# Performance work log

Measured on AMD Instinct MI355X. Metric: run time of the kernel, lower is better.

## Reference

```python
import jax, jax.numpy as jnp
from jax import lax

D_MODEL = 2048
BATCH = 4
SEQ = 4096
DEPTH = 4
DEC_BATCH = 16
DEC_SEQ = 64
PAST_LEN = 1024

CHUNK = 64
N_A_LAYERS = DEPTH // 2
N_B_LAYERS = DEPTH - N_A_LAYERS
GLA_HEADS = 4
GLA_DK = D_MODEL // 2 // GLA_HEADS
GLA_DV = D_MODEL // GLA_HEADS
GLA_RANK = 16
GLA_TAU = 16.0
GLA_QK = GLA_HEADS * GLA_DK
GLA_VR = GLA_HEADS * GLA_DV
GLA_IN = 2 * GLA_QK + 2 * GLA_VR + GLA_RANK
ATT_HEADS = 16
ATT_KV_HEADS = 4
ATT_DH = D_MODEL // ATT_HEADS
ATT_GROUP = ATT_HEADS // ATT_KV_HEADS
LEFT_CHUNKS = 8
ATT_WINDOW = LEFT_CHUNKS * CHUNK
ATT_BAND = ATT_WINDOW + CHUNK
MAX_REL = 256
N_REL = 2 * MAX_REL + 1
D_FF = 5632
CONV_W = 3
EPS = 1e-6


def _rms_norm(x, g):
    xf = x.astype(jnp.float32)
    y = xf * lax.rsqrt(jnp.mean(xf * xf, axis=-1, keepdims=True) + EPS)
    return (y * g.astype(jnp.float32)).astype(x.dtype)


def _gla_scan(q, k, v, gk, s0):
    B, T, H, DK = q.shape
    DV = v.shape[-1]
    n = -(-T // CHUNK)
    pad = n * CHUNK - T

    def blocks(a):
        a = jnp.pad(a.astype(jnp.float32), ((0, 0), (0, pad), (0, 0), (0, 0)))
        return jnp.moveaxis(a.reshape(B, n, CHUNK, H, a.shape[-1]), 1, 0)

    tri = jnp.tril(jnp.ones((CHUNK, CHUNK), bool))[None, :, :, None, None]

    def step(S, blk):
        qc, kc, vc, gc = blk
        b = jnp.cumsum(gc, axis=1)
        decay = jnp.exp(jnp.where(tri, b[:, :, None] - b[:, None, :], -jnp.inf))
        att = jnp.einsum('bthk,bshk,btshk->bhts', qc, kc, decay)
        o = (jnp.einsum('bhts,bshv->bthv', att, vc)
             + jnp.einsum('bthk,bhkv->bthv', qc * jnp.exp(b), S))
        b_end = b[:, -1]
        S = (jnp.exp(b_end)[..., None] * S
             + jnp.einsum('bshk,bshv->bhkv', kc * jnp.exp(b_end[:, None] - b), vc))
        return S, o

    S, o = lax.scan(step, s0.astype(jnp.float32), (blocks(q), blocks(k), blocks(v), blocks(gk)))
    o = jnp.moveaxis(o, 0, 1).reshape(B, n * CHUNK, H, DV)[:, :T]
    return o.astype(v.dtype), S.astype(s0.dtype)


def _gla_mixer(h, s0, w_in, w_gate, b_gate, head_norm, w_o):
    B, T, _ = h.shape
    proj = h @ w_in
    q, k, v, r, g_low = jnp.split(
        proj, [GLA_QK, 2 * GLA_QK, 2 * GLA_QK + GLA_VR, 2 * GLA_QK + 2 * GLA_VR], axis=-1)
    q = q.reshape(B, T, GLA_HEADS, GLA_DK) * (GLA_DK ** -0.5)
    k = k.reshape(B, T, GLA_HEADS, GLA_DK)
    v = v.reshape(B, T, GLA_HEADS, GLA_DV)
    gk = jax.nn.log_sigmoid((g_low @ w_gate + b_gate).astype(jnp.float32)) / GLA_TAU
    gk = gk.reshape(B, T, GLA_HEADS, GLA_DK)
    o, s_new = _gla_scan(q, k, v, gk, s0)
    o = _rms_norm(o, head_norm).reshape(B, T, GLA_VR) * jax.nn.silu(r)
    return o @ w_o, s_new


def _attend(q, k, v, q_pos, k_pos, k_valid, rel_bias):
    B, Tq = q.shape[:2]
    Tk = k.shape[1]
    qg = q.reshape(B, Tq, ATT_KV_HEADS, ATT_GROUP, ATT_DH)
    s = jnp.einsum('bqngd,bknd->bngqk', qg, k).astype(jnp.float32) * (ATT_DH ** -0.5)
    rel = jnp.clip(q_pos[:, None] - k_pos[None, :], -MAX_REL, MAX_REL) + MAX_REL
    bias = rel_bias[:, rel].astype(jnp.float32).reshape(ATT_KV_HEADS, ATT_GROUP, Tq, Tk)
    s = jnp.where(k_valid[None, None, None, None, :], s + bias[None], -jnp.inf)
    p = jax.nn.softmax(s, axis=-1)
    o = jnp.einsum('bngqk,bknd->bqngd', p.astype(v.dtype), v)
    return o.reshape(B, Tq, ATT_HEADS, ATT_DH)


def _band_attention_prompt(q, k, v, rel_bias):
    B, S = q.shape[:2]
    n = S // CHUNK
    kp = jnp.pad(k, ((0, 0), (ATT_WINDOW, 0), (0, 0), (0, 0)))
    vp = jnp.pad(v, ((0, 0), (ATT_WINDOW, 0), (0, 0), (0, 0)))
    qb = jnp.moveaxis(q.reshape(B, n, CHUNK, ATT_HEADS, ATT_DH), 1, 0)

    def one(args):
        c, qc = args
        start = c * CHUNK
        kb = lax.dynamic_slice_in_dim(kp, start, ATT_BAND, axis=1)
        vb = lax.dynamic_slice_in_dim(vp, start, ATT_BAND, axis=1)
        q_pos = start + jnp.arange(CHUNK)
        k_pos = start - ATT_WINDOW + jnp.arange(ATT_BAND)
        return _attend(qc, kb, vb, q_pos, k_pos, k_pos >= 0, rel_bias)

    o = lax.map(one, (jnp.arange(n), qb))
    return jnp.moveaxis(o, 0, 1).reshape(B, S, ATT_HEADS, ATT_DH)


def _band_attention_step(q, k_new, v_new, k_cache, v_cache, rel_bias):
    T = q.shape[1]
    W = k_cache.shape[1]
    k = jnp.concatenate([k_cache.astype(k_new.dtype), k_new], axis=1)
    v = jnp.concatenate([v_cache.astype(v_new.dtype), v_new], axis=1)
    q_pos = PAST_LEN + jnp.arange(T)
    k_pos = jnp.concatenate([PAST_LEN - W + jnp.arange(W), PAST_LEN + jnp.arange(T)])
    return _attend(q, k, v, q_pos, k_pos, k_pos >= 0, rel_bias)


def _conv_ffn(h, prev, w_up, conv_w, conv_b, w_down):
    T = h.shape[1]
    gate, val = jnp.split(h @ w_up, 2, axis=-1)
    ext = jnp.concatenate([prev.astype(gate.dtype), gate], axis=1)
    conv = conv_b
    for j in range(CONV_W):
        conv = conv + conv_w[j] * ext[:, j:j + T]
    return (jax.nn.silu(conv) * val) @ w_down, ext[:, T:]


def _trunk(x, gla_s0, conv_s0, k_cache, v_cache, norm_gains, gla_w_in, gla_w_gate,
           gla_b_gate, gla_head_norm, gla_w_o, kv_norm, att_w_kv, att_w_q, att_rel_bias,
           att_w_o, ffn_w_up, ffn_conv_w, ffn_conv_b, ffn_w_down):
    prompt = k_cache is None
    B, T, _ = x.shape
    gla_new, conv_new = [], []
    k_sh = v_sh = None
    for l in range(DEPTH):
        g = norm_gains[l]
        if l == N_A_LAYERS:
            kv = _rms_norm(x, kv_norm) @ att_w_kv
            k_sh, v_sh = jnp.split(kv, 2, axis=-1)
            k_sh = k_sh.reshape(B, T, ATT_KV_HEADS, ATT_DH)
            v_sh = v_sh.reshape(B, T, ATT_KV_HEADS, ATT_DH)
        h = _rms_norm(x, g[0])
        if l < N_A_LAYERS:
            m, s = _gla_mixer(h, gla_s0[l], gla_w_in[l], gla_w_gate[l], gla_b_gate[l],
                              gla_head_norm[l], gla_w_o[l])
            gla_new.append(s)
        else:
            j = l - N_A_LAYERS
            q = (h @ att_w_q[j]).reshape(B, T, ATT_HEADS, ATT_DH)
            if prompt:
                o = _band_attention_prompt(q, k_sh, v_sh, att_rel_bias[j])
            else:
                o = _band_attention_step(q, k_sh, v_sh, k_cache, v_cache, att_rel_bias[j])
            m = o.reshape(B, T, ATT_HEADS * ATT_DH) @ att_w_o[j]
        x = x + _rms_norm(m, g[1])
        f, c = _conv_ffn(_rms_norm(x, g[2]), conv_s0[l], ffn_w_up[l], ffn_conv_w[l],
                         ffn_conv_b[l], ffn_w_down[l])
        conv_new.append(c)
        x = x + _rms_norm(f, g[3])
    if prompt:
        keep = min(ATT_WINDOW, T)
        k_rows, v_rows = k_sh[:, T - keep:], v_sh[:, T - keep:]
    else:
        k_rows, v_rows = k_sh, v_sh
    return x, jnp.stack(gla_new), jnp.stack(conv_new), k_rows, v_rows


def setup_inputs(seed: int = 0) -> dict:
    key = jax.random.key(seed)
    ks = jax.random.split(key, 24)
    f32 = jnp.float32

    def nrm(k, shape, scale):
        return jax.random.normal(k, shape, f32) * scale

    kv_win = min(ATT_WINDOW, PAST_LEN)
    return {
        "x_prompt": nrm(ks[0], (BATCH, SEQ, D_MODEL), 1.0),
        "x_sample": nrm(ks[1], (DEC_BATCH, DEC_SEQ, D_MODEL), 1.0),
        "state_gla": nrm(ks[2], (N_A_LAYERS, DEC_BATCH, GLA_HEADS, GLA_DK, GLA_DV), 1.0),
        "state_ffn_conv": nrm(ks[3], (DEPTH, DEC_BATCH, CONV_W - 1, D_FF), 1.0),
        "cache_k": nrm(ks[4], (DEC_BATCH, kv_win, ATT_KV_HEADS, ATT_DH), 1.0),
        "cache_v": nrm(ks[5], (DEC_BATCH, kv_win, ATT_KV_HEADS, ATT_DH), 1.0),
        "norm_gains": 1.0 + nrm(ks[6], (DEPTH, 4, D_MODEL), 0.05),
        "gla_w_in": nrm(ks[7], (N_A_LAYERS, D_MODEL, GLA_IN), D_MODEL ** -0.5),
        "gla_w_gate": nrm(ks[8], (N_A_LAYERS, GLA_RANK, GLA_QK), GLA_RANK ** -0.5),
        "gla_b_gate": nrm(ks[9], (N_A_LAYERS, GLA_QK), 0.1),
        "gla_head_norm": 1.0 + nrm(ks[10], (N_A_LAYERS, GLA_DV), 0.05),
        "gla_w_o": nrm(ks[11], (N_A_LAYERS, GLA_VR, D_MODEL), GLA_VR ** -0.5),
        "kv_norm": 1.0 + nrm(ks[12], (D_MODEL,), 0.05),
        "att_w_kv": nrm(ks[13], (D_MODEL, 2 * ATT_KV_HEADS * ATT_DH), D_MODEL ** -0.5),
        "att_w_q": nrm(ks[14], (N_B_LAYERS, D_MODEL, ATT_HEADS * ATT_DH), D_MODEL ** -0.5),
        "att_rel_bias": nrm(ks[15], (N_B_LAYERS, ATT_HEADS, N_REL), 0.1),
        "att_w_o": nrm(ks[16], (N_B_LAYERS, ATT_HEADS * ATT_DH, D_MODEL), (ATT_HEADS * ATT_DH) ** -0.5),
        "ffn_w_up": nrm(ks[17], (DEPTH, D_MODEL, 2 * D_FF), D_MODEL ** -0.5),
        "ffn_conv_w": nrm(ks[18], (DEPTH, CONV_W, D_FF), CONV_W ** -0.5),
        "ffn_conv_b": nrm(ks[19], (DEPTH, D_FF), 0.02),
        "ffn_w_down": nrm(ks[20], (DEPTH, D_FF, D_MODEL), D_FF ** -0.5),
    }


def reference(x_prompt, x_sample, state_gla, state_ffn_conv, cache_k, cache_v, norm_gains,
              gla_w_in, gla_w_gate, gla_b_gate, gla_head_norm, gla_w_o, kv_norm, att_w_kv,
              att_w_q, att_rel_bias, att_w_o, ffn_w_up, ffn_conv_w, ffn_conv_b, ffn_w_down):
    B = x_prompt.shape[0]
    gla_zero = jnp.zeros((N_A_LAYERS, B, GLA_HEADS, GLA_DK, GLA_DV), x_prompt.dtype)
    conv_zero = jnp.zeros((DEPTH, B, CONV_W - 1, D_FF), x_prompt.dtype)
    y_prompt, gla_p, conv_p, k_p, v_p = _trunk(
        x_prompt, gla_zero, conv_zero, None, None, norm_gains, gla_w_in, gla_w_gate,
        gla_b_gate, gla_head_norm, gla_w_o, kv_norm, att_w_kv, att_w_q, att_rel_bias,
        att_w_o, ffn_w_up, ffn_conv_w, ffn_conv_b, ffn_w_down)
    y_sample, gla_s, conv_s, k_s, v_s = _trunk(
        x_sample, state_gla, state_ffn_conv, cache_k, cache_v, norm_gains, gla_w_in,
        gla_w_gate, gla_b_gate, gla_head_norm, gla_w_o, kv_norm, att_w_kv, att_w_q,
        att_rel_bias, att_w_o, ffn_w_up, ffn_conv_w, ffn_conv_b, ffn_w_down)
    return (y_prompt, y_sample, gla_p, gla_s, conv_p, conv_s, k_p, v_p, k_s, v_s)
```

## Files before the change

kernel.hip:

```cpp
#include <hip/hip_runtime.h>
#include <hip/hip_cooperative_groups.h>
#include <cstdio>
#include <cstdint>
#define LAS __attribute__((address_space(3)))
__device__ __forceinline__ int opq_tid() { int t = threadIdx.x; asm volatile("" : "+v"(t)); return t; }
namespace pg8 {
#define PG8_LAS __attribute__((address_space(3)))
typedef unsigned short bf16_t;
typedef short bf16x8 __attribute__((ext_vector_type(8)));
typedef float f32x4 __attribute__((ext_vector_type(4)));
typedef unsigned u32x4 __attribute__((ext_vector_type(4)));
constexpr int BM = 256, BK = 64, HALF = 128, HTB = HALF * BK * 2  , STAGE_BYTES = 8 * HTB, NXCD = 8, WGM = 8;

__host__ __device__ __forceinline__ int lds_byte(int r, int c) { const int st = (r >> 4) * 2 + (c >> 5), rr = r & 15, cc = c & 31, ob = rr * 64 + cc * 2; return st * 1024 + (ob ^ (((ob >> 9) & 1) << 5)); }
__host__ __device__ __forceinline__ void stage_rc(int b, int& R, int& C) { const int st = b / 1024, sb = b % 1024, swz = sb ^ (((sb >> 9) & 1) << 5); R = (st >> 1) * 16 + swz / 64; C = (st & 1) * 32 + (swz % 64) / 2; }
__host__ __device__ __forceinline__ int perm32(int rho) { const int n = rho >> 4, i = rho & 15; return 8 * (i >> 2) + 4 * n + (i & 3); }

struct Unit { int pm, pn, ks, nt; };
struct Gemm { const bf16_t* A; const bf16_t* Bt; int M, N, K; };

struct StaticOrder {
    int nM, nN, nwg, G, c;
    __host__ __device__ void init(int M, int N, int G_, int c_) { nM = M / BM; nN = N / BM; nwg = nM * nN; G = G_; c = c_; }
    __host__ __device__ bool next(int i, Unit& u) const {
        const long L = (long)i * G + c; if (L >= nwg) return false;
        int wgid = (int)L; { const int q = nwg / NXCD, r = nwg % NXCD, xcd = wgid % NXCD, off = wgid / NXCD; wgid = (xcd < r ? xcd * (q + 1) : r * (q + 1) + (xcd - r) * q) + off; }
        const int nig = WGM * nN, gid = wgid / nig, fm = gid * WGM, gsz = (nM - fm) < WGM ? (nM - fm) : WGM;
        u.pm = fm + ((wgid % nig) % gsz); u.pn = (wgid % nig) / gsz; u.ks = 0; u.nt = 0; return true;
    }
    __device__ __forceinline__ void a_ready(const Unit&) const {}
    __device__ __forceinline__ void done(const Unit&) const {}
};
struct TailSplitOrder {
    int nMf, nMt, nN, nfull, S, ntk, G, c;
    __host__ __device__ void init(int nMf_, int nMt_, int N, int S_, int K, int G_, int c_) { nMf = nMf_; nMt = nMt_; nN = N / BM; nfull = nMf * nN; S = S_; ntk = K / BK / S_; G = G_; c = c_; }
    __host__ __device__ bool next(int i, Unit& u) const {
        const long L = (long)i * G + c;
        const bool full = L < nfull;
        const int r = (int)(L - nfull);
        if (!full && r >= nMt * nN * S) return false;
        int wgid = full ? (int)L : 0; { const int q = nfull / NXCD, rr = nfull % NXCD, xcd = wgid % NXCD, off = wgid / NXCD; wgid = (xcd < rr ? xcd * (q + 1) : rr * (q + 1) + (xcd - rr) * q) + off; }
        const int nig = WGM * nN, gid = wgid / nig, fm = gid * WGM, gsz = (nMf - fm) < WGM ? (nMf - fm) : WGM;
        const int fpm = fm + ((wgid % nig) % gsz), fpn = (wgid % nig) / gsz;
        const int rc = full ? 0 : r, tile = rc / S;
        const int pm_ = full ? fpm : nMf + tile % nMt, pn_ = full ? fpn : tile / nMt, ks_ = full ? 0 : rc % S, nt_ = full ? 0 : ntk;
        u.pm = pm_; u.pn = pn_; u.ks = ks_; u.nt = nt_; return true;
    }
    __device__ __forceinline__ void a_ready(const Unit&) const {}
    __device__ __forceinline__ void done(const Unit&) const {}
};
typedef unsigned u32x2v __attribute__((ext_vector_type(2)));
typedef float f32x2c_t __attribute__((ext_vector_type(2))); typedef __bf16 bf16x2c_t __attribute__((ext_vector_type(2)));
__device__ __forceinline__ unsigned cvt_pk_bf16(float lo, float hi) { f32x2c_t v = {lo, hi}; bf16x2c_t b = __builtin_convertvector(v, bf16x2c_t); return __builtin_bit_cast(unsigned, b); }

struct EpiGen {
    static constexpr bool PERM = true, AFTER_DRAIN = false;
    bf16_t* O; int ldc; int kvq; bf16_t* KVP; bf16_t* KVS; float* okp; float* ovp; float* oks; float* ovs; const float* rs;
    __device__ __forceinline__ void operator()(const f32x4 (&acc)[2][2][4][2], const Unit& u, int wr, int wc, int fr, int fq) const {
        const int row0 = u.pm * BM + wr * 64 + fr;
        if (!kvq || u.pn >= 4) {
            const int col0 = u.pn * BM - (kvq ? 1024 : 0) + wc * 32 + 8 * fq;
#pragma unroll
            for (int ai = 0; ai < 2; ++ai)
#pragma unroll
                for (int m = 0; m < 4; ++m) { bf16_t* rowp = O + (size_t)(row0 + ai * HALF + m * 16) * ldc + col0; const float rr = rs[row0 + ai * HALF + m * 16];
#pragma unroll
                    for (int bj = 0; bj < 2; ++bj) { const f32x4 v0 = acc[ai][bj][m][0] * rr, v1 = acc[ai][bj][m][1] * rr;
                        u32x4 w; w.x = cvt_pk_bf16(v0[0], v0[1]); w.y = cvt_pk_bf16(v0[2], v0[3]); w.z = cvt_pk_bf16(v1[0], v1[1]); w.w = cvt_pk_bf16(v1[2], v1[3]);
                        *(u32x4*)(rowp + bj * HALF) = w; } }
        } else {
            const int col0 = u.pn * BM + wc * 32 + 8 * fq;
            const bool isv = col0 >= 512; const int oc = isv ? col0 - 512 : col0;
#pragma unroll
            for (int ai = 0; ai < 2; ++ai)
#pragma unroll
                for (int m = 0; m < 4; ++m) {
                    const int r = row0 + ai * HALF + m * 16; const float rr = rs[r];
                    bf16_t* rowp; float* fo = nullptr;
                    if (r < 16384) { rowp = KVP + (size_t)r * 1024 + col0; const int t = r & 4095;
                        if (t >= 3584) fo = (isv ? ovp : okp) + ((size_t)(r >> 12) * 512 + (t - 3584)) * 512 + oc; }
                    else { const int rs = r - 16384, b = rs >> 6, t = rs & 63; rowp = KVS + ((size_t)b * 576 + 512 + t) * 1024 + col0; fo = (isv ? ovs : oks) + (size_t)rs * 512 + oc; }
#pragma unroll
                    for (int bj = 0; bj < 2; ++bj) { const f32x4 v0 = acc[ai][bj][m][0] * rr, v1 = acc[ai][bj][m][1] * rr;
                        u32x4 w; w.x = cvt_pk_bf16(v0[0], v0[1]); w.y = cvt_pk_bf16(v0[2], v0[3]); w.z = cvt_pk_bf16(v1[0], v1[1]); w.w = cvt_pk_bf16(v1[2], v1[3]);
                        *(u32x4*)(rowp + bj * HALF) = w;
                        if (fo) { *(f32x4*)(fo + bj * HALF) = v0; *(f32x4*)(fo + bj * HALF + 4) = v1; } } }
        }
    }
};
struct EpiF32 {
    static constexpr bool PERM = false, AFTER_DRAIN = false;
    bf16_t* O; int ldc; float* P; int prow0; size_t pstride;
    __device__ __forceinline__ void operator()(const f32x4 (&acc)[2][2][4][2], const Unit& u, int wr, int wc, int fr, int fq) const {
        const int row0 = u.pm * BM + wr * 64 + fr, col0 = u.pn * BM + wc * 32 + 4 * fq;
        if (u.nt) {
            float* base = P + (size_t)u.ks * pstride - (size_t)prow0 * ldc;
#pragma unroll
            for (int ai = 0; ai < 2; ++ai)
#pragma unroll
                for (int m = 0; m < 4; ++m) { float* rowp = base + (size_t)(row0 + ai * HALF + m * 16) * ldc + col0;
#pragma unroll
                    for (int bj = 0; bj < 2; ++bj)
#pragma unroll
                        for (int n = 0; n < 2; ++n) *(f32x4*)(rowp + bj * HALF + n * 16) = acc[ai][bj][m][n]; }
        } else {
#pragma unroll
            for (int ai = 0; ai < 2; ++ai)
#pragma unroll
                for (int m = 0; m < 4; ++m) { bf16_t* rowp = O + (size_t)(row0 + ai * HALF + m * 16) * ldc + col0;
#pragma unroll
                    for (int bj = 0; bj < 2; ++bj)
#pragma unroll
                        for (int n = 0; n < 2; ++n) { const f32x4 v = acc[ai][bj][m][n]; u32x2v w; w.x = cvt_pk_bf16(v[0], v[1]); w.y = cvt_pk_bf16(v[2], v[3]); *(u32x2v*)(rowp + bj * HALF + n * 16) = w; } }
        }
    }
};

struct EpiUp {
    static constexpr bool PERM = true, AFTER_DRAIN = false;
    bf16_t* HF; const float* cw; const float* cb; float* GT; float* GH; float* VH; const float* rs;
    __device__ __forceinline__ void operator()(const f32x4 (&acc)[2][2][4][2], const Unit& u, int wr, int wc, int fr, int fq) const {
        const int lane = fr | (fq << 4);
        const int src1 = (lane & 48) | ((fr + 15) & 15), src2 = (lane & 48) | ((fr + 14) & 15);
        const int jb = 128 * u.pn + 32 * wc + 8 * fq;
#pragma unroll
        for (int n = 0; n < 2; ++n) {
            const int j0 = jb + 4 * n;
            const f32x4 w0 = *(const f32x4*)(cw + j0), w1 = *(const f32x4*)(cw + 5632 + j0), w2 = *(const f32x4*)(cw + 2 * 5632 + j0), bb = *(const f32x4*)(cb + j0);
#pragma unroll
            for (int ai = 0; ai < 2; ++ai) {
                f32x4 p1 = (f32x4){0.f, 0.f, 0.f, 0.f}, p2 = p1;
#pragma unroll
                for (int m = 0; m < 4; ++m) {
                    const float rr = rs[u.pm * BM + ai * HALF + wr * 64 + m * 16 + fr];
                    const f32x4 G = acc[ai][0][m][n] * rr, V = acc[ai][1][m][n] * rr;
                    f32x4 r1, r2;
#pragma unroll
                    for (int e = 0; e < 4; ++e) { r1[e] = __shfl(G[e], src1); r2[e] = __shfl(G[e], src2); }
                    const f32x4 g1 = fr >= 1 ? r1 : p1, g2 = fr >= 2 ? r2 : p2;
                    const f32x4 c = bb + w0 * g2 + w1 * g1 + w2 * G;
                    f32x4 h;
#pragma unroll
                    for (int e = 0; e < 4; ++e) h[e] = c[e] * __builtin_amdgcn_rcpf(1.f + __expf(-c[e])) * V[e];
                    const int row = u.pm * BM + ai * HALF + wr * 64 + m * 16 + fr;
                    if (m == 0 && fr < 2) { const size_t o = ((size_t)(row >> 6) * 2 + fr) * 5632 + j0; *(f32x4*)(GH + o) = G; *(f32x4*)(VH + o) = V; }
                    else { u32x2v w; w.x = cvt_pk_bf16(h[0], h[1]); w.y = cvt_pk_bf16(h[2], h[3]); *(u32x2v*)(HF + (size_t)row * 5632 + j0) = w; }
                    if (m == 3 && fr >= 14) { const size_t o = ((size_t)(row >> 6) * 2 + (fr - 14)) * 5632 + j0; *(f32x4*)(GT + o) = G; }
                    p1 = r1; p2 = r2;
                }
            }
        }
    }
};
template <class Epi, class Sched, bool ALIGN_EPI = false, bool SP2 = false>
__device__ __forceinline__ void gemm_phase(PG8_LAS unsigned char* lds, const Gemm g, const Sched& S, const Epi& E) {
    const int tid = opq_tid(), wid = __builtin_amdgcn_readfirstlane(tid >> 6), lane = tid & 63, wr = wid >> 2, wc = wid & 3, fr = lane & 15, fq = lane >> 4;
    const int K = g.K, nt = K / BK;
    unsigned voffA[2], voffB[2];
#pragma unroll
    for (int i = 0; i < 2; ++i) { int R, C; stage_rc(tid * 16 + i * 8192, R, C); const int Rb = Epi::PERM ? ((R & ~31) + perm32(R & 31)) : R;
        voffA[i] = (unsigned)(R * K + C) * 2u; voffB[i] = (unsigned)(Rb * K + C) * 2u; }
    const size_t kstep = (size_t)(BK * 2);
    const size_t hstep = (size_t)HALF * K * 2;
    const size_t tstep = 2 * hstep;
    const unsigned ldsw = (unsigned)wid * 1024u;
    const int aoff = lds_byte(wr * 64 + fr, fq * 8), boff = lds_byte(wc * 32 + fr, fq * 8);
#define PG8_SA(b, h) (((b) * 2 + (h)) * HTB)
#define PG8_SB(b, h) ((4 + (b) * 2 + (h)) * HTB)
#define PG8_STAGE(bufoff, gbase, voff) do { _Pragma("unroll") for (int _i = 0; _i < 2; ++_i) \
        __builtin_amdgcn_global_load_lds((const unsigned*)((const char*)(gbase) + (voff)[_i]), (PG8_LAS unsigned*)(lds + (bufoff) + ldsw + _i * 8192), 16, 0, 0); } while (0)
#define PG8_LDA(dst, b, h) do { _Pragma("unroll") for (int m = 0; m < 4; ++m) _Pragma("unroll") for (int k = 0; k < 2; ++k) dst[m][k] = *(const PG8_LAS bf16x8*)(lds + PG8_SA(b, h) + aoff + m * 2048 + k * 1024); } while (0)
#define PG8_LDB(dst, b, h) do { _Pragma("unroll") for (int n = 0; n < 2; ++n) _Pragma("unroll") for (int k = 0; k < 2; ++k) dst[n][k] = *(const PG8_LAS bf16x8*)(lds + PG8_SB(b, h) + boff + n * 2048 + k * 1024); } while (0)
#define PG8_MMA(ai, bj, At, Bt) do { __builtin_amdgcn_s_setprio(1); _Pragma("unroll") for (int m = 0; m < 4; ++m) _Pragma("unroll") for (int n = 0; n < 2; ++n) _Pragma("unroll") for (int k = 0; k < 2; ++k) \
        acc[ai][bj][m][n] = __builtin_amdgcn_mfma_f32_16x16x32_bf16(Bt[n][k], At[m][k], acc[ai][bj][m][n], 0, 0, 0); __builtin_amdgcn_s_setprio(0); } while (0)
#define PG8_WAIT_V(n) asm volatile("s_waitcnt vmcnt(" #n ")" ::: "memory")
#define PG8_WAIT_L(n) asm volatile("s_waitcnt lgkmcnt(" #n ")" ::: "memory")
#define PG8_BAR __builtin_amdgcn_s_barrier()
#define PG8_SCHED __builtin_amdgcn_sched_barrier(0)
    Unit cur, nxt; int ui = 0;
    if (!S.next(0, cur)) return;
    f32x4 acc[2][2][4][2];
#pragma unroll
    for (int a = 0; a < 2; ++a)
#pragma unroll
        for (int b = 0; b < 2; ++b)
#pragma unroll
            for (int m = 0; m < 4; ++m)
#pragma unroll
                for (int n = 0; n < 2; ++n) acc[a][b][m][n] = (f32x4){0.f, 0.f, 0.f, 0.f};
    bf16x8 At[4][2], B0[2][2], B1[2][2];
    const char* cA = (const char*)g.A + (size_t)cur.pm * tstep + (size_t)cur.ks * cur.nt * (BK * 2); const char* cB = (const char*)g.Bt + (size_t)cur.pn * tstep + (size_t)cur.ks * cur.nt * (BK * 2);
    S.a_ready(cur);
    if constexpr (SP2) {
        PG8_STAGE(PG8_SB(0, 0), cB, voffB); PG8_STAGE(PG8_SB(0, 1), cB + hstep, voffB); PG8_STAGE(PG8_SA(0, 0), cA, voffA); PG8_STAGE(PG8_SA(0, 1), cA + hstep, voffA);
        if (wr == 1) PG8_BAR;
        PG8_WAIT_V(2); PG8_BAR;
        PG8_STAGE(PG8_SB(1, 0), cB + kstep, voffB); PG8_STAGE(PG8_SA(1, 0), cA + kstep, voffA); PG8_STAGE(PG8_SB(1, 1), cB + hstep + kstep, voffB);
        PG8_WAIT_V(6); PG8_BAR;
    } else {
        PG8_STAGE(PG8_SB(0, 0), cB, voffB); PG8_STAGE(PG8_SA(0, 0), cA, voffA); PG8_STAGE(PG8_SB(0, 1), cB + hstep, voffB); PG8_STAGE(PG8_SA(0, 1), cA + hstep, voffA);
        if (wr == 1) PG8_BAR;
        PG8_WAIT_V(4); PG8_BAR;
        PG8_STAGE(PG8_SB(1, 0), cB + kstep, voffB); PG8_STAGE(PG8_SA(1, 0), cA + kstep, voffA); PG8_STAGE(PG8_SB(1, 1), cB + hstep + kstep, voffB);
        PG8_WAIT_V(6); PG8_BAR;
    }
    for (;;) {
        const bool has_next = S.next(ui + 1, nxt);
        const char* nA = has_next ? (const char*)g.A + (size_t)nxt.pm * tstep + (size_t)nxt.ks * nxt.nt * (BK * 2) : cA; const char* nB = has_next ? (const char*)g.Bt + (size_t)nxt.pn * tstep + (size_t)nxt.ks * nxt.nt * (BK * 2) : cB;
        const int ntu = cur.nt ? cur.nt : nt;
        for (int t = 0; t < ntu; t += 2) {
            const bool last = (t == ntu - 2);
            const char* a1 = cA + (size_t)(t + 1) * kstep;
            const char* a2 = last ? nA : cA + (size_t)(t + 2) * kstep; const char* b2 = last ? nB : cB + (size_t)(t + 2) * kstep;
            const char* a3 = a2 + kstep; const char* b3 = b2 + kstep;
            if (last && has_next) S.a_ready(nxt);
            if constexpr (SP2) {
            PG8_LDB(B0, 0, 0); PG8_LDB(B1, 0, 1); PG8_SCHED; PG8_LDA(At, 0, 0); PG8_STAGE(PG8_SA(1, 1), a1 + hstep, voffA);
            PG8_WAIT_V(8); PG8_WAIT_L(0); PG8_BAR; PG8_MMA(0, 0, At, B0); PG8_MMA(0, 1, At, B1); PG8_BAR; PG8_SCHED;
            PG8_LDA(At, 0, 1); PG8_STAGE(PG8_SB(0, 0), b2, voffB); PG8_STAGE(PG8_SB(0, 1), b2 + hstep, voffB); PG8_STAGE(PG8_SA(0, 0), a2, voffA);
            PG8_WAIT_V(8); PG8_WAIT_L(0); PG8_BAR; PG8_MMA(1, 0, At, B0); PG8_MMA(1, 1, At, B1); PG8_BAR; PG8_SCHED;
            PG8_LDB(B0, 1, 0); PG8_LDB(B1, 1, 1); PG8_SCHED; PG8_LDA(At, 1, 0); PG8_STAGE(PG8_SA(0, 1), a2 + hstep, voffA);
            PG8_WAIT_V(8); PG8_WAIT_L(0); PG8_BAR; PG8_MMA(0, 0, At, B0); PG8_MMA(0, 1, At, B1); PG8_BAR; PG8_SCHED;
            PG8_LDA(At, 1, 1); PG8_STAGE(PG8_SB(1, 0), b3, voffB); PG8_STAGE(PG8_SB(1, 1), b3 + hstep, voffB); PG8_STAGE(PG8_SA(1, 0), a3, voffA);
            PG8_WAIT_V(8); PG8_WAIT_L(0); PG8_BAR; PG8_MMA(1, 0, At, B0); PG8_MMA(1, 1, At, B1); PG8_BAR; PG8_SCHED;
            } else {
            PG8_LDB(B0, 0, 0); PG8_SCHED; PG8_LDA(At, 0, 0); PG8_STAGE(PG8_SA(1, 1), a1 + hstep, voffA);
            PG8_WAIT_L(8); PG8_BAR; PG8_WAIT_L(0); PG8_MMA(0, 0, At, B0); PG8_BAR; PG8_SCHED;
            PG8_LDB(B1, 0, 1); PG8_STAGE(PG8_SB(0, 0), b2, voffB);
            PG8_BAR; PG8_WAIT_L(0); PG8_MMA(0, 1, At, B1); PG8_BAR;
            PG8_LDA(At, 0, 1); PG8_STAGE(PG8_SA(0, 0), a2, voffA);
            PG8_BAR; PG8_WAIT_L(0); PG8_MMA(1, 0, At, B0); PG8_BAR; PG8_SCHED;
            PG8_STAGE(PG8_SB(0, 1), b2 + hstep, voffB);
            PG8_WAIT_V(6); PG8_BAR; PG8_MMA(1, 1, At, B1); PG8_BAR;
            PG8_LDB(B0, 1, 0); PG8_SCHED; PG8_LDA(At, 1, 0); PG8_STAGE(PG8_SA(0, 1), a2 + hstep, voffA);
            PG8_WAIT_L(8); PG8_BAR; PG8_WAIT_L(0); PG8_MMA(0, 0, At, B0); PG8_BAR; PG8_SCHED;
            PG8_LDB(B1, 1, 1); PG8_STAGE(PG8_SB(1, 0), b3, voffB);
            PG8_BAR; PG8_WAIT_L(0); PG8_MMA(0, 1, At, B1); PG8_BAR;
            PG8_LDA(At, 1, 1); PG8_STAGE(PG8_SA(1, 0), a3, voffA);
            PG8_BAR; PG8_WAIT_L(0); PG8_MMA(1, 0, At, B0); PG8_BAR; PG8_SCHED;
            PG8_STAGE(PG8_SB(1, 1), b3 + hstep, voffB);
            PG8_WAIT_V(6); PG8_BAR; PG8_MMA(1, 1, At, B1); PG8_BAR;
            }
        }
        if constexpr (ALIGN_EPI) { if (wr == 0) PG8_BAR; }
        if constexpr (!Epi::AFTER_DRAIN) { E(acc, cur, wr, wc, fr, fq); S.done(cur); }
        if (!has_next) break;
#pragma unroll
        for (int a = 0; a < 2; ++a)
#pragma unroll
            for (int b = 0; b < 2; ++b)
#pragma unroll
                for (int m = 0; m < 4; ++m)
#pragma unroll
                    for (int n = 0; n < 2; ++n) acc[a][b][m][n] = (f32x4){0.f, 0.f, 0.f, 0.f};
        cur = nxt; cA = nA; cB = nB; ++ui;
        if constexpr (ALIGN_EPI) { if (wr == 1) PG8_BAR; }
    }
    PG8_WAIT_V(0);
    if constexpr (!ALIGN_EPI) { if (wr == 0) PG8_BAR; }
    PG8_BAR;
    if constexpr (Epi::AFTER_DRAIN) { E.fused(acc, cur, wr, wc, fr, fq, lds, wid, lane); S.done(cur); }
#undef PG8_SA
#undef PG8_SB
#undef PG8_STAGE
#undef PG8_LDA
#undef PG8_LDB
#undef PG8_MMA
#undef PG8_WAIT_V
#undef PG8_WAIT_L
#undef PG8_BAR
#undef PG8_SCHED
}
}
#define XB_TMO      128
#define XB_XCNT(j)  (256  + 64 * (j))
#define XB_XSUB(j)  (1280 + 64 * (j))
#define XB_XGEN(j)  (2304 + 64 * (j))
#define XB_TOP      3328
#define XB_TOPGEN   3392
// ... 168 lines not shown
        jit = r_; jqcols = 0; jgain = nullptr; jqscale = 1.f; jperm = 0; const int j = j_; \
        if (j < 2)       { jW = a->in[7] + (size_t)j * 2048 * NINR; jldw = NINR; jK = 2048; jncols = 6144; jgain = gains + (j * 4 + 0) * 2048; jqcols = 1024; jqscale = 0.0625f; jWT = (bf16_t*)(ws + WS_WIN) + (size_t)j * NIN * 2048; } \
        else if (j < 4)  { const int l = j - 2; jW = a->in[11] + (size_t)l * 2048 * 2048; jldw = 2048; jK = 2048; jncols = 2048; jWT = (bf16_t*)(ws + WS_GWO) + (size_t)l * 2048 * 2048; } \
        else if (j == 4) { jW = a->in[13]; jldw = 1024; jK = 2048; jncols = 1024; jgain = a->in[12]; jWT = (bf16_t*)(ws + WS_WKVQ); } \
        else if (j == 5) { jW = a->in[14]; jldw = 2048; jK = 2048; jncols = 2048; jgain = gains + (2 * 4 + 0) * 2048; jqcols = 2048; jqscale = 0.12751743074602625f  ; jWT = (bf16_t*)(ws + WS_WKVQ) + (size_t)1024 * 2048; } \
        else if (j == 6) { jW = a->in[14] + (size_t)2048 * 2048; jldw = 2048; jK = 2048; jncols = 2048; jgain = gains + (3 * 4 + 0) * 2048; jqcols = 2048; jqscale = 0.12751743074602625f; jWT = (bf16_t*)(ws + WS_WQ3); } \
        else if (j < 9)  { const int l = j - 7; jW = a->in[16] + (size_t)l * 2048 * 2048; jldw = 2048; jK = 2048; jncols = 2048; jWT = (bf16_t*)(ws + WS_AWO) + (size_t)l * 2048 * 2048; } \
        else if (j < 13) { const int l = j - 9; jW = a->in[17] + (size_t)l * 2048 * NUP; jldw = NUP; jK = 2048; jncols = NUP; jgain = gains + (l * 4 + 2) * 2048; jWT = (bf16_t*)(ws + WS_WUP) + (size_t)l * NUP * 2048; jperm = 1; } \
        else             { const int l = j - 13; jW = a->in[20] + (size_t)l * DFF * 2048; jldw = 2048; jK = DFF; jncols = 2048; jWT = (bf16_t*)(ws + WS_WDN) + (size_t)l * 2048 * DFF; } } while (0)
__device__ __forceinline__ int layer_tile(int L, int v) {
    if (L < 2) { if (v < 3072) return L * 3072 + v; v -= 3072; if (v < 1024) return 6144 + L * 1024 + v; v -= 1024; if (v < 5632) return 12800 + L * 5632 + v; v -= 5632; return 35328 + L * 2816 + v; }
    if (L == 2) { if (v < 512) return 8192 + v; v -= 512; if (v < 1024) return 8704 + v; v -= 1024; if (v < 1024) return 10752 + v; v -= 1024; if (v < 5632) return 12800 + 2 * 5632 + v; v -= 5632; return 35328 + 2 * 2816 + v; }
    if (v < 1024) return 9728 + v; v -= 1024; if (v < 1024) return 11776 + v; v -= 1024; if (v < 5632) return 12800 + 3 * 5632 + v; v -= 5632; return 35328 + 3 * 2816 + v;
}
__device__ __forceinline__ void convert_layer_tiles(CArgs* a, LAS unsigned char* lds, int L, int v0, int v1, int widx, int nw) {
    const int tid = opq_tid(), lane = tid & 63, wave = __builtin_amdgcn_readfirstlane(tid >> 6);
    LAS unsigned* scr = (LAS unsigned*)(lds + wave * 16384);
    unsigned char* ws = a->ws; const float* gains = a->in[6];
    f32x4 v[16], vn[16]; float gv[16], gn[16];
    const float* cW; int cldw, cK, cncols, cqcols, cperm, cit; const float* cgain; float cqscale; bf16_t* cWT;
    int vi = v0 + widx;
    if (vi < v1) { P0_JOB(layer_tile(L, vi), cW, cldw, cK, cncols, cgain, cqcols, cqscale, cWT, cperm, cit); tr_load(v, gv, cW, cldw, cncols, cgain, cit, lane); }
    while (vi < v1) {
        const int nx = vi + nw;
        const float* nW = cW; int nldw = cldw, nK = cK, nncols = cncols, nqcols = cqcols, nperm = cperm, nit = cit; const float* ngain = cgain; float nqscale = cqscale; bf16_t* nWT = cWT;
        if (nx < v1) { P0_JOB(layer_tile(L, nx), nW, nldw, nK, nncols, ngain, nqcols, nqscale, nWT, nperm, nit); tr_load(vn, gn, nW, nldw, nncols, ngain, nit, lane); }
        tr_store(v, gv, cK, cncols, cqcols, cqscale, cWT, scr, cit, lane, cperm);
#pragma unroll
        for (int q = 0; q < 16; ++q) { v[q] = vn[q]; gv[q] = gn[q]; }
        cW = nW; cldw = nldw; cK = nK; cncols = nncols; cgain = ngain; cqcols = nqcols; cqscale = nqscale; cWT = nWT; cperm = nperm; cit = nit;
        vi = nx;
    }
}
__device__ __forceinline__ void convert_in_phase(CArgs* a, LAS unsigned char* lds, int G, int bx, int l, int rem, int pf0, int pf1, int LL = -1, int q0 = 0, int q1 = 0) {
    if (G != 256 || bx < rem) return;
    if (LL < 0 && l >= 3) return;
    const int L = LL >= 0 ? LL : l + 1;
    const int NT = (L < 2) ? 12544 : (L == 2 ? 11008 : 10496);
    const int p0 = LL >= 0 ? q0 : (int)((long)NT * pf0 / 1024), p1 = LL >= 0 ? q1 : (int)((long)NT * pf1 / 1024), nI = 256 - rem, cnt = (p1 - p0 + nI - 1) / nI;
    const int v0 = p0 + (bx - rem) * cnt, v1 = (v0 + cnt < p1) ? v0 + cnt : p1;
    const int wave = __builtin_amdgcn_readfirstlane((int)(threadIdx.x >> 6));
    __syncthreads();
    convert_layer_tiles(a, lds, L, v0, v1, wave, 8);
}
__device__ __forceinline__ void p0_prologue(CArgs* a, LAS unsigned char* lds, int vcu, int G) {
    const int tid = opq_tid(), lane = tid & 63, wave = __builtin_amdgcn_readfirstlane(tid >> 6);
    LAS unsigned* scr = (LAS unsigned*)(lds + wave * 16384);
    const int gw = vcu * NWAVES + wave, NGW = G * NWAVES;
    unsigned char* ws = a->ws;
    const float* gains = a->in[6];
    if (G == 256) convert_layer_tiles(a, lds, 0, 0, 3072, gw, NGW);
    else { convert_layer_tiles(a, lds, 0, 0, 12544, gw, NGW); convert_layer_tiles(a, lds, 1, 0, 12544, gw, NGW); convert_layer_tiles(a, lds, 2, 0, 11008, gw, NGW); convert_layer_tiles(a, lds, 3, 0, 10496, gw, NGW); }
    const int gt = vcu * 512 + tid, NT = G * 512;
    for (int i = gt; i < 2 * 2048 * 256; i += NT) {
        const int l = i / (2048 * 256), r = i % (2048 * 256), n = r / 2048, k = r % 2048;
        float v = 0.f;
        if (n < 16) v = a->in[7][((size_t)l * 2048 + k) * NINR + 6144 + n] * gains[(l * 4 + 0) * 2048 + k];
        ((bf16_t*)(ws + WS_WIN))[((size_t)l * NIN + 6144 + n) * 2048 + k] = (bf16_t)f2bf(v);
    }
    {
        f32x4 v[8], vn[8];
        int row = gw;
        if (row < M) { const float* xr = row < MP ? a->in[0] + (size_t)row * DM : a->in[1] + (size_t)(row - MP) * DM;
#pragma unroll
            for (int j = 0; j < 8; ++j) v[j] = __builtin_nontemporal_load((const f32x4*)(xr + 4 * lane + 256 * j)); }
        for (; row < M; row += NGW) {
            const int nr = row + NGW;
            if (nr < M) { const float* xr = nr < MP ? a->in[0] + (size_t)nr * DM : a->in[1] + (size_t)(nr - MP) * DM;
#pragma unroll
                for (int j = 0; j < 8; ++j) vn[j] = __builtin_nontemporal_load((const f32x4*)(xr + 4 * lane + 256 * j)); }
            float s = 0.f;
#pragma unroll
            for (int j = 0; j < 8; ++j) s += (v[j][0] * v[j][0] + v[j][1] * v[j][1]) + (v[j][2] * v[j][2] + v[j][3] * v[j][3]);
            const float r = rsqrtf(wave_sum(s) * (1.f / DM) + EPS);
            bf16_t* hr = (bf16_t*)(ws + WS_XB) + (size_t)row * DM;
#pragma unroll
            for (int j = 0; j < 8; ++j) { u32x2 w; w.x = pk2(v[j][0], v[j][1]); w.y = pk2(v[j][2], v[j][3]); *(u32x2*)(hr + 4 * lane + 256 * j) = w; }
            if (lane == 0) ((float*)(ws + WS_RS))[row] = r;
#pragma unroll
            for (int j = 0; j < 8; ++j) v[j] = vn[j];
        }
    }
}

// ... 555 lines not shown
#ifndef R_X3
#define R_X3 1
#endif
#ifndef R_X2
#define R_X2 1
#endif
#ifndef R_ATT
#define R_ATT 1
#endif
#ifndef R_CONV
#define R_CONV 1
#endif
#define GSYNC() do { if (lo < 0) grid.sync(); else xcd_barrier(bar); } while (0)
#define SEAM() do { ++ph; if (ph > lo && ph < hi) { for (int r_ = 0; r_ < R_SYNC; ++r_) GSYNC(); } } while (0)
#ifndef R_GEMM
#define R_GEMM 1
#endif
#define REP(n, call) do { for (int q_ = 0; q_ < (n); ++q_) { call; if (q_ + 1 < (n)) xcd_barrier(bar); } } while (0)

    if (RUN) REP(R_P0, p0_prologue(get_args(), lds, vcu, G));
    SEAM();
#pragma unroll 1
    for (int l = 0; l < 4; ++l) {
        if (RUN) {
            CArgs* a = get_args(); unsigned char* ws = a->ws; const bf16_t* H = (const bf16_t*)(ws + WS_XB);
            pg8::Gemm g; pg8::EpiGen E{};
            if (l < 2) { g = pg8::Gemm{H, (const bf16_t*)(ws + WS_WIN) + (size_t)l * NIN * 2048, M, NIN, 2048}; E.O = (bf16_t*)(ws + WS_PROJ); E.ldc = NIN; E.kvq = 0; }
            else if (l == 2) { g = pg8::Gemm{H, (const bf16_t*)(ws + WS_WKVQ), M, 3072, 2048}; E.O = (bf16_t*)(ws + WS_Q); E.ldc = DM; E.kvq = 1; }
            else { g = pg8::Gemm{H, (const bf16_t*)(ws + WS_WQ3), M, 2048, 2048}; E.O = (bf16_t*)(ws + WS_Q); E.ldc = DM; E.kvq = 0; }
            if (l == 2) kvs_cache_convert(a, vcu, G);
            E.rs = (const float*)(ws + WS_RS); E.KVP = (bf16_t*)(ws + WS_KVP); E.KVS = (bf16_t*)(ws + WS_KVS); E.okp = a->out + OUT_KP; E.ovp = a->out + OUT_VP; E.oks = a->out + OUT_KS; E.ovs = a->out + OUT_VS;
            pg8::StaticOrder S; S.init(g.M, g.N, G, bx);
            REP(R_GEMM, (pg8::gemm_phase<pg8::EpiGen, pg8::StaticOrder, true, true>(lds, g, S, E)));
            if (l == 0) convert_in_phase(a, lds, G, bx, l, 164, 0, 0, 0, 3072, 12544); else if (l == 1) convert_in_phase(a, lds, G, bx, l, 164, 0, 348); else if (l == 2) convert_in_phase(a, lds, G, bx, l, 48, 0, 553);
        }
        SEAM();
        if (l < 2) {
            if (RUN) REP(R_PRE, gla_pre(get_args(), lds, vcu, G, l));
            SEAM();
            if (RUN) REP(R_X2, gla_x2(get_args(), lds, vcu, G, l));
            SEAM();
            if (RUN) REP(R_X3, gla_x3(get_args(), lds, vcu, G, l));
            SEAM();
        } else {
            if (RUN) REP(R_ATT, attn_phase(get_args(), lds, vcu, G, l - 2));
            SEAM();
        }
        if (RUN) {
            unsigned char* ws = get_args()->ws; bf16_t* MF = (bf16_t*)(ws + WS_MF);
            const bf16_t* W = l < 2 ? (const bf16_t*)(ws + WS_GWO) + (size_t)l * 2048 * 2048 : (const bf16_t*)(ws + WS_AWO) + (size_t)(l - 2) * 2048 * 2048;
            pg8::Gemm g{(const bf16_t*)(ws + WS_OG), W, M, 2048, 2048}; pg8::EpiF32 E{MF, DM, (float*)(ws + WS_MFP), MP, (size_t)MS * DM};
            pg8::TailSplitOrder S; S.init(MP / 256, MS / 256, 2048, 8, 2048, G, bx);
            REP(R_GEMM, (pg8::gemm_phase<pg8::EpiF32, pg8::TailSplitOrder, true, true>(lds, g, S, E)));
        }
        SEAM();
        if (RUN) norm_pass(get_args(), lds, vcu, G, get_args()->in[6] + (l * 4 + 1) * 2048, false, true, 8);
        SEAM();
        if (RUN) {
            unsigned char* ws = get_args()->ws; const bf16_t* H = (const bf16_t*)(ws + WS_XB);
            CArgs* a = get_args();
            pg8::Gemm g{H, (const bf16_t*)(ws + WS_WUP) + (size_t)l * NUP * 2048, M, NUP, 2048};
            pg8::EpiUp E{(bf16_t*)(ws + WS_HF), a->in[18] + (size_t)l * 3 * DFF, a->in[19] + (size_t)l * DFF, (float*)(ws + WS_GT), (float*)(ws + WS_GH), (float*)(ws + WS_VH), (const float*)(ws + WS_RS)};
            pg8::StaticOrder S; S.init(g.M, g.N, G, bx);
            REP(R_GEMM, (pg8::gemm_phase<pg8::EpiUp, pg8::StaticOrder, true, true>(lds, g, S, E)));
            if (l == 0) convert_in_phase(a, lds, G, bx, l, 176, 0, 450); else if (l == 1) convert_in_phase(a, lds, G, bx, l, 176, 348, 649); else convert_in_phase(a, lds, G, bx, l, 176, 553, 764);
        }
        SEAM();
        if (RUN) REP(R_CONV, conv_pass(get_args(), vcu, G, l));
        SEAM();
        if (RUN) {
            unsigned char* ws = get_args()->ws; bf16_t* MF = (bf16_t*)(ws + WS_MF);
            pg8::Gemm g{(const bf16_t*)(ws + WS_HF), (const bf16_t*)(ws + WS_WDN) + (size_t)l * 2048 * DFF, M, 2048, DFF}; pg8::EpiF32 E{MF, DM, (float*)(ws + WS_MFP), MP, (size_t)MS * DM};
            pg8::TailSplitOrder S; S.init(MP / 256, MS / 256, 2048, 4, DFF, G, bx);
            REP(R_GEMM, (pg8::gemm_phase<pg8::EpiF32, pg8::TailSplitOrder, true, true>(lds, g, S, E)));
            if (l == 0) convert_in_phase(get_args(), lds, G, bx, l, 128, 450, 1024); else if (l == 1) convert_in_phase(get_args(), lds, G, bx, l, 128, 649, 1024); else convert_in_phase(get_args(), lds, G, bx, l, 128, 764, 1024);
        }
        SEAM();
        if (RUN) norm_pass(get_args(), lds, vcu, G, get_args()->in[6] + (l * 4 + 3) * 2048, false, l < 3, 4);
        SEAM();
    }
#undef RUN
#undef SEAM
}

extern "C" void kernel_launch(void* const* d_in, const int* in_sizes, int n_in, void* d_out, int out_size, void* d_ws, size_t ws_size, hipStream_t stream) {
    static int grid = 0;
    if (grid == 0) {
        if (n_in != 21 || ws_size < WS_END6) { fprintf(stderr, "kernel_launch: unexpected n_in %d / ws_size %zu (need %zu)\n", n_in, ws_size, (size_t)WS_END6); grid = -1; return; }
        int dev = 0, cus = 0, per_cu = 0;
        hipGetDevice(&dev); hipDeviceGetAttribute(&cus, hipDeviceAttributeMultiprocessorCount, dev);
        hipFuncSetAttribute((const void*)yoco_fwd, hipFuncAttributeMaxDynamicSharedMemorySize, LDS_BYTES);
        hipOccupancyMaxActiveBlocksPerMultiprocessor(&per_cu, (const void*)yoco_fwd, 512, LDS_BYTES);
        if (per_cu < 1) { fprintf(stderr, "kernel_launch: occupancy query says %d blocks per CU\n", per_cu); per_cu = 1; }
        (void)hipGetLastError();
        grid = cus * per_cu;
    }
    if (grid < 0) return;
    if (hipMemsetAsync((char*)d_ws + WS_CTL, 0, CTL_BYTES, stream) != hipSuccess) { fprintf(stderr, "memset failed\n"); return; }
    Args a{};
    for (int i = 0; i < 21; ++i) a.in[i] = (const float*)d_in[i];
    a.out = (float*)d_out; a.ws = (unsigned char*)d_ws; a.ph_lo = 0; a.ph_hi = 1000;
    void* args[] = {&a};
    hipError_t e = hipLaunchCooperativeKernel((const void*)yoco_fwd, dim3(grid), dim3(512), args, LDS_BYTES, stream);
    if (e != hipSuccess) fprintf(stderr, "cooperative launch failed: %s (grid %d)\n", hipGetErrorString(e), grid);
}
```

Before: 7.584 ms.

## Prefetch epilogue row scales and conv weights into LDS; restructure weight conversion schedule

The GEMM epilogues for the generic and up-projection GEMMs now read per-row RMS scales, and for the up-projection also the depthwise conv weights and bias, from double-buffered LDS. These values are loaded asynchronously with global_load_lds while the tile's main loop runs, instead of being read from global memory inside the epilogue. Separately, the bf16 weight conversion schedule moves: layer 0 is now converted entirely in the prologue, and the interleaved conversion slices for later layers are redistributed. This hides global latency in the epilogue but adds LDS traffic, and it moves more conversion work into the serial prologue.

```diff
diff --git a/kernel.hip b/kernel.hip
--- a/kernel.hip
+++ b/kernel.hip
@@ -56,6 +56,11 @@
 struct EpiGen {
     static constexpr bool PERM = true, AFTER_DRAIN = false;
     bf16_t* O; int ldc; int kvq; bf16_t* KVP; bf16_t* KVS; float* okp; float* ovp; float* oks; float* ovs; const float* rs;
+    int par; PG8_LAS unsigned char* ldsb;
+    __device__ __forceinline__ void prefetch(const Unit& u, int p, int wid, int lane, PG8_LAS unsigned char* lds) {
+        ldsb = lds;
+        if (wid < 4) __builtin_amdgcn_global_load_lds((const unsigned*)(rs + (size_t)u.pm * BM + wid * 64 + lane), (PG8_LAS unsigned*)(lds + 131072 + p * 1024 + wid * 256), 4, 0, 0);
+    }
     __device__ __forceinline__ void operator()(const f32x4 (&acc)[2][2][4][2], const Unit& u, int wr, int wc, int fr, int fq) const {
         const int row0 = u.pm * BM + wr * 64 + fr;
         if (!kvq || u.pn >= 4) {
@@ -63,7 +68,7 @@
 #pragma unroll
             for (int ai = 0; ai < 2; ++ai)
 #pragma unroll
-                for (int m = 0; m < 4; ++m) { bf16_t* rowp = O + (size_t)(row0 + ai * HALF + m * 16) * ldc + col0; const float rr = rs[row0 + ai * HALF + m * 16];
+                for (int m = 0; m < 4; ++m) { bf16_t* rowp = O + (size_t)(row0 + ai * HALF + m * 16) * ldc + col0; const float rr = ((const PG8_LAS float*)(ldsb + 131072 + par * 1024))[wr * 64 + fr + ai * HALF + m * 16];
 #pragma unroll
                     for (int bj = 0; bj < 2; ++bj) { const f32x4 v0 = acc[ai][bj][m][0] * rr, v1 = acc[ai][bj][m][1] * rr;
                         u32x4 w; w.x = cvt_pk_bf16(v0[0], v0[1]); w.y = cvt_pk_bf16(v0[2], v0[3]); w.z = cvt_pk_bf16(v1[0], v1[1]); w.w = cvt_pk_bf16(v1[2], v1[3]);
@@ -75,7 +80,7 @@
             for (int ai = 0; ai < 2; ++ai)
 #pragma unroll
                 for (int m = 0; m < 4; ++m) {
-                    const int r = row0 + ai * HALF + m * 16; const float rr = rs[r];
+                    const int r = row0 + ai * HALF + m * 16; const float rr = ((const PG8_LAS float*)(ldsb + 131072 + par * 1024))[wr * 64 + fr + ai * HALF + m * 16];
                     bf16_t* rowp; float* fo = nullptr;
                     if (r < 16384) { rowp = KVP + (size_t)r * 1024 + col0; const int t = r & 4095;
                         if (t >= 3584) fo = (isv ? ovp : okp) + ((size_t)(r >> 12) * 512 + (t - 3584)) * 512 + oc; }
@@ -91,6 +96,7 @@
 struct EpiF32 {
     static constexpr bool PERM = false, AFTER_DRAIN = false;
     bf16_t* O; int ldc; float* P; int prow0; size_t pstride;
+    int par; __device__ __forceinline__ void prefetch(const Unit&, int, int, int, PG8_LAS unsigned char*) {}
     __device__ __forceinline__ void operator()(const f32x4 (&acc)[2][2][4][2], const Unit& u, int wr, int wc, int fr, int fq) const {
         const int row0 = u.pm * BM + wr * 64 + fr, col0 = u.pn * BM + wc * 32 + 4 * fq;
         if (u.nt) {
@@ -119,6 +125,14 @@
 struct EpiUp {
     static constexpr bool PERM = true, AFTER_DRAIN = false;
     bf16_t* HF; const float* cw; const float* cb; float* GT; float* GH; float* VH; const float* rs;
+    int par; PG8_LAS unsigned char* ldsb;
+    __device__ __forceinline__ void prefetch(const Unit& u, int p, int wid, int lane, PG8_LAS unsigned char* lds) {
+        ldsb = lds;
+        if (wid < 4) __builtin_amdgcn_global_load_lds((const unsigned*)(rs + (size_t)u.pm * BM + wid * 64 + lane), (PG8_LAS unsigned*)(lds + 131072 + p * 1024 + wid * 256), 4, 0, 0);
+        const int arr = wid >> 1, hf = wid & 1;
+        const float* src = (arr < 3 ? cw + (size_t)arr * 5632 : cb) + 128 * u.pn + hf * 64 + lane;
+        __builtin_amdgcn_global_load_lds((const unsigned*)src, (PG8_LAS unsigned*)(lds + 133120 + p * 2048 + arr * 512 + hf * 256), 4, 0, 0);
+    }
     __device__ __forceinline__ void operator()(const f32x4 (&acc)[2][2][4][2], const Unit& u, int wr, int wc, int fr, int fq) const {
         const int lane = fr | (fq << 4);
         const int src1 = (lane & 48) | ((fr + 15) & 15), src2 = (lane & 48) | ((fr + 14) & 15);
@@ -126,13 +140,14 @@
 #pragma unroll
         for (int n = 0; n < 2; ++n) {
             const int j0 = jb + 4 * n;
-            const f32x4 w0 = *(const f32x4*)(cw + j0), w1 = *(const f32x4*)(cw + 5632 + j0), w2 = *(const f32x4*)(cw + 2 * 5632 + j0), bb = *(const f32x4*)(cb + j0);
+            const PG8_LAS float* cwl = (const PG8_LAS float*)(ldsb + 133120 + par * 2048) + 32 * wc + 8 * fq + 4 * n;
+            const f32x4 w0 = *(const PG8_LAS f32x4*)cwl, w1 = *(const PG8_LAS f32x4*)(cwl + 128), w2 = *(const PG8_LAS f32x4*)(cwl + 256), bb = *(const PG8_LAS f32x4*)(cwl + 384);
 #pragma unroll
             for (int ai = 0; ai < 2; ++ai) {
                 f32x4 p1 = (f32x4){0.f, 0.f, 0.f, 0.f}, p2 = p1;
 #pragma unroll
                 for (int m = 0; m < 4; ++m) {
-                    const float rr = rs[u.pm * BM + ai * HALF + wr * 64 + m * 16 + fr];
+                    const float rr = ((const PG8_LAS float*)(ldsb + 131072 + par * 1024))[ai * HALF + wr * 64 + m * 16 + fr];
                     const f32x4 G = acc[ai][0][m][n] * rr, V = acc[ai][1][m][n] * rr;
                     f32x4 r1, r2;
 #pragma unroll
@@ -153,7 +168,8 @@
     }
 };
 template <class Epi, class Sched, bool ALIGN_EPI = false, bool SP2 = false>
-__device__ __forceinline__ void gemm_phase(PG8_LAS unsigned char* lds, const Gemm g, const Sched& S, const Epi& E) {
+__device__ __forceinline__ void gemm_phase(PG8_LAS unsigned char* lds, const Gemm g, const Sched& S, const Epi& E_) {
+    Epi E = E_;
     const int tid = opq_tid(), wid = __builtin_amdgcn_readfirstlane(tid >> 6), lane = tid & 63, wr = wid >> 2, wc = wid & 3, fr = lane & 15, fq = lane >> 4;
     const int K = g.K, nt = K / BK;
     unsigned voffA[2], voffB[2];
@@ -191,6 +207,7 @@
     bf16x8 At[4][2], B0[2][2], B1[2][2];
     const char* cA = (const char*)g.A + (size_t)cur.pm * tstep + (size_t)cur.ks * cur.nt * (BK * 2); const char* cB = (const char*)g.Bt + (size_t)cur.pn * tstep + (size_t)cur.ks * cur.nt * (BK * 2);
     S.a_ready(cur);
+    E.prefetch(cur, 0, wid, lane, lds);
     if constexpr (SP2) {
         PG8_STAGE(PG8_SB(0, 0), cB, voffB); PG8_STAGE(PG8_SB(0, 1), cB + hstep, voffB); PG8_STAGE(PG8_SA(0, 0), cA, voffA); PG8_STAGE(PG8_SA(0, 1), cA + hstep, voffA);
         if (wr == 1) PG8_BAR;
@@ -243,8 +260,9 @@
             }
         }
         if constexpr (ALIGN_EPI) { if (wr == 0) PG8_BAR; }
-        if constexpr (!Epi::AFTER_DRAIN) { E(acc, cur, wr, wc, fr, fq); S.done(cur); }
+        if constexpr (!Epi::AFTER_DRAIN) { E.par = ui & 1; E(acc, cur, wr, wc, fr, fq); S.done(cur); }
         if (!has_next) break;
+        E.prefetch(nxt, (ui + 1) & 1, wid, lane, lds);
 #pragma unroll
         for (int a = 0; a < 2; ++a)
 #pragma unroll
@@ -479,16 +497,14 @@
         vi = nx;
     }
 }
-__device__ __forceinline__ void convert_in_phase(CArgs* a, LAS unsigned char* lds, int G, int bx, int l, int rem, int pf0, int pf1, int LL = -1, int q0 = 0, int q1 = 0) {
-    if (G != 256 || bx < rem) return;
-    if (LL < 0 && l >= 3) return;
-    const int L = LL >= 0 ? LL : l + 1;
-    const int NT = (L < 2) ? 12544 : (L == 2 ? 11008 : 10496);
-    const int p0 = LL >= 0 ? q0 : (int)((long)NT * pf0 / 1024), p1 = LL >= 0 ? q1 : (int)((long)NT * pf1 / 1024), nI = 256 - rem, cnt = (p1 - p0 + nI - 1) / nI;
+__device__ __forceinline__ void convert_in_phase(CArgs* a, LAS unsigned char* lds, int G, int bx, int l, int rem, int pf0, int pf1) {
+    if (G != 256 || l >= 3 || bx < rem) return;
+    const int NT = (l + 1 < 2) ? 12544 : (l + 1 == 2 ? 11008 : 10496);
+    const int p0 = (int)((long)NT * pf0 / 1024), p1 = (int)((long)NT * pf1 / 1024), nI = 256 - rem, cnt = (p1 - p0 + nI - 1) / nI;
     const int v0 = p0 + (bx - rem) * cnt, v1 = (v0 + cnt < p1) ? v0 + cnt : p1;
     const int wave = __builtin_amdgcn_readfirstlane((int)(threadIdx.x >> 6));
     __syncthreads();
-    convert_layer_tiles(a, lds, L, v0, v1, wave, 8);
+    convert_layer_tiles(a, lds, l + 1, v0, v1, wave, 8);
 }
 __device__ __forceinline__ void p0_prologue(CArgs* a, LAS unsigned char* lds, int vcu, int G) {
     const int tid = opq_tid(), lane = tid & 63, wave = __builtin_amdgcn_readfirstlane(tid >> 6);
@@ -496,7 +512,7 @@
     const int gw = vcu * NWAVES + wave, NGW = G * NWAVES;
     unsigned char* ws = a->ws;
     const float* gains = a->in[6];
-    if (G == 256) convert_layer_tiles(a, lds, 0, 0, 3072, gw, NGW);
+    if (G == 256) convert_layer_tiles(a, lds, 0, 0, 12544, gw, NGW);
     else { convert_layer_tiles(a, lds, 0, 0, 12544, gw, NGW); convert_layer_tiles(a, lds, 1, 0, 12544, gw, NGW); convert_layer_tiles(a, lds, 2, 0, 11008, gw, NGW); convert_layer_tiles(a, lds, 3, 0, 10496, gw, NGW); }
     const int gt = vcu * 512 + tid, NT = G * 512;
     for (int i = gt; i < 2 * 2048 * 256; i += NT) {
@@ -1118,7 +1134,7 @@
             E.rs = (const float*)(ws + WS_RS); E.KVP = (bf16_t*)(ws + WS_KVP); E.KVS = (bf16_t*)(ws + WS_KVS); E.okp = a->out + OUT_KP; E.ovp = a->out + OUT_VP; E.oks = a->out + OUT_KS; E.ovs = a->out + OUT_VS;
             pg8::StaticOrder S; S.init(g.M, g.N, G, bx);
             REP(R_GEMM, (pg8::gemm_phase<pg8::EpiGen, pg8::StaticOrder, true, true>(lds, g, S, E)));
-            if (l == 0) convert_in_phase(a, lds, G, bx, l, 164, 0, 0, 0, 3072, 12544); else if (l == 1) convert_in_phase(a, lds, G, bx, l, 164, 0, 348); else if (l == 2) convert_in_phase(a, lds, G, bx, l, 48, 0, 553);
+            if (l < 2) convert_in_phase(a, lds, G, bx, l, 164, 0, 348); else if (l == 2) convert_in_phase(a, lds, G, bx, l, 48, 0, 553);
         }
         SEAM();
         if (l < 2) {
@@ -1135,7 +1151,7 @@
         if (RUN) {
             unsigned char* ws = get_args()->ws; bf16_t* MF = (bf16_t*)(ws + WS_MF);
             const bf16_t* W = l < 2 ? (const bf16_t*)(ws + WS_GWO) + (size_t)l * 2048 * 2048 : (const bf16_t*)(ws + WS_AWO) + (size_t)(l - 2) * 2048 * 2048;
-            pg8::Gemm g{(const bf16_t*)(ws + WS_OG), W, M, 2048, 2048}; pg8::EpiF32 E{MF, DM, (float*)(ws + WS_MFP), MP, (size_t)MS * DM};
+            pg8::Gemm g{(const bf16_t*)(ws + WS_OG), W, M, 2048, 2048}; pg8::EpiF32 E{MF, DM, (float*)(ws + WS_MFP), MP, (size_t)MS * DM, 0};
             pg8::TailSplitOrder S; S.init(MP / 256, MS / 256, 2048, 8, 2048, G, bx);
             REP(R_GEMM, (pg8::gemm_phase<pg8::EpiF32, pg8::TailSplitOrder, true, true>(lds, g, S, E)));
         }
@@ -1146,20 +1162,20 @@
             unsigned char* ws = get_args()->ws; const bf16_t* H = (const bf16_t*)(ws + WS_XB);
             CArgs* a = get_args();
             pg8::Gemm g{H, (const bf16_t*)(ws + WS_WUP) + (size_t)l * NUP * 2048, M, NUP, 2048};
-            pg8::EpiUp E{(bf16_t*)(ws + WS_HF), a->in[18] + (size_t)l * 3 * DFF, a->in[19] + (size_t)l * DFF, (float*)(ws + WS_GT), (float*)(ws + WS_GH), (float*)(ws + WS_VH), (const float*)(ws + WS_RS)};
+            pg8::EpiUp E{(bf16_t*)(ws + WS_HF), a->in[18] + (size_t)l * 3 * DFF, a->in[19] + (size_t)l * DFF, (float*)(ws + WS_GT), (float*)(ws + WS_GH), (float*)(ws + WS_VH), (const float*)(ws + WS_RS), 0, lds};
             pg8::StaticOrder S; S.init(g.M, g.N, G, bx);
             REP(R_GEMM, (pg8::gemm_phase<pg8::EpiUp, pg8::StaticOrder, true, true>(lds, g, S, E)));
-            if (l == 0) convert_in_phase(a, lds, G, bx, l, 176, 0, 450); else if (l == 1) convert_in_phase(a, lds, G, bx, l, 176, 348, 649); else convert_in_phase(a, lds, G, bx, l, 176, 553, 764);
+            if (l < 2) convert_in_phase(a, lds, G, bx, l, 176, 348, 649); else convert_in_phase(a, lds, G, bx, l, 176, 553, 764);
         }
         SEAM();
         if (RUN) REP(R_CONV, conv_pass(get_args(), vcu, G, l));
         SEAM();
         if (RUN) {
             unsigned char* ws = get_args()->ws; bf16_t* MF = (bf16_t*)(ws + WS_MF);
-            pg8::Gemm g{(const bf16_t*)(ws + WS_HF), (const bf16_t*)(ws + WS_WDN) + (size_t)l * 2048 * DFF, M, 2048, DFF}; pg8::EpiF32 E{MF, DM, (float*)(ws + WS_MFP), MP, (size_t)MS * DM};
+            pg8::Gemm g{(const bf16_t*)(ws + WS_HF), (const bf16_t*)(ws + WS_WDN) + (size_t)l * 2048 * DFF, M, 2048, DFF}; pg8::EpiF32 E{MF, DM, (float*)(ws + WS_MFP), MP, (size_t)MS * DM, 0};
             pg8::TailSplitOrder S; S.init(MP / 256, MS / 256, 2048, 4, DFF, G, bx);
             REP(R_GEMM, (pg8::gemm_phase<pg8::EpiF32, pg8::TailSplitOrder, true, true>(lds, g, S, E)));
-            if (l == 0) convert_in_phase(get_args(), lds, G, bx, l, 128, 450, 1024); else if (l == 1) convert_in_phase(get_args(), lds, G, bx, l, 128, 649, 1024); else convert_in_phase(get_args(), lds, G, bx, l, 128, 764, 1024);
+            if (l < 2) convert_in_phase(get_args(), lds, G, bx, l, 128, 649, 1024); else convert_in_phase(get_args(), lds, G, bx, l, 128, 764, 1024);
         }
         SEAM();
         if (RUN) norm_pass(get_args(), lds, vcu, G, get_args()->in[6] + (l * 4 + 3) * 2048, false, l < 3, 4);
```

New measurement: 7.514 ms. No clear change (-0.9%).
